# Performance work log

Hardware: AMD Instinct MI355X
Metric: run time of the kernel (lower is better)

## Reference

```python
"""Hybrid decoder block with parallel head groups (Hymba-style integration).

One layer, over all SEQ positions at once:
  h = x + 1/2 * SwiGLU_1(RMSNorm(h))                        (macaron half-step FFN, before mixing)
  u = RMSNorm(h); proj = u @ W_in                           (one combined input projection)
     columns -> [HGRN2 group: q | f | i | g] [short-conv group: B | C | v]
     HGRN2 group : 8 heads x 128, gated linear recurrence with state expansion, chunkwise, causal
     conv group  : y = B * conv_w3(C * v), depthwise causal width-3 convolution, 8 channel groups
  h = h + W_out(concat(groupnorm outputs))                  (one output projection)
  h = h + 1/2 * SwiGLU_2(RMSNorm(h))                        (macaron half-step FFN, after mixing)
  h = h + sigmoid(RMSNorm(h) @ W_pg) * (p[i] @ W_pe)        (per-layer input embedding)
  y = RMSNorm_final(h)
Inputs : x (BATCH, SEQ, D_MODEL), p (DEPTH, BATCH, SEQ, 256), parameters stacked over DEPTH.
Output : (BATCH, SEQ, D_MODEL).
"""
import jax, jax.numpy as jnp
from jax import lax

D_MODEL = 2048
BATCH = 4
SEQ = 2048
DEPTH = 1

PLE_DIM = 256
MIX_W = D_MODEL
HGRN_W = MIX_W // 2
CONV_W = MIX_W - HGRN_W
HGRN_HEAD_DIM = 128
HGRN_HEADS = HGRN_W // HGRN_HEAD_DIM
HGRN_CHUNK = 64
CONV_K = 3
CONV_GROUPS = 8
D_FF = 5632
EPS = 1e-6
MIX_IN = 4 * HGRN_W + 3 * CONV_W
SPLITS = [HGRN_W, 2 * HGRN_W, 3 * HGRN_W, 4 * HGRN_W,
          4 * HGRN_W + CONV_W, 4 * HGRN_W + 2 * CONV_W]


def rms_norm(x, g):
    xf = x.astype(jnp.float32)
    r = lax.rsqrt(jnp.mean(xf * xf, axis=-1, keepdims=True) + EPS)
    return (xf * r).astype(x.dtype) * g


def swiglu(x, w_gate, w_up, w_down):
    return (jax.nn.silu(x @ w_gate) * (x @ w_up)) @ w_down


def hgrn2_chunked(q, f_logit, v, lb):
    """HGRN2 recurrence. q, f_logit, v: (B, S, H, Dh); lb: (H, Dh) lower bound.
    f_t = lb + (1-lb) sigmoid(f_logit_t); k_t = 1 - f_t
    S_t = diag(f_t) S_{t-1} + k_t outer v_t ;  o_t = S_t^T silu(q_t)
    Chunkwise: intra-chunk masked pairwise decays, inter-chunk state carried by scan."""
    bsz, s, h, dh = q.shape
    nc = s // HGRN_CHUNK
    qf = jax.nn.silu(q.astype(jnp.float32))
    f = lb + (1.0 - lb) * jax.nn.sigmoid(f_logit.astype(jnp.float32))
    k = 1.0 - f
    log_f = jnp.log(f)
    vf = v.astype(jnp.float32)

    def to_chunks(a):
        return a.reshape(bsz, nc, HGRN_CHUNK, h, dh).transpose(1, 0, 3, 2, 4)

    qc, kc, vc, lc = to_chunks(qf), to_chunks(k), to_chunks(vf), to_chunks(log_f)
    bc = jnp.cumsum(lc, axis=-2)
    causal = jnp.tril(jnp.ones((HGRN_CHUNK, HGRN_CHUNK), dtype=bool))

    def step(state, xs):
        qx, kx, vx, bx = xs
        rel = bx[..., :, None, :] - bx[..., None, :, :]
        decay = jnp.exp(jnp.where(causal[:, :, None], rel, -jnp.inf))
        scores = jnp.einsum('bhtk,bhsk,bhtsk->bhts', qx, kx, decay)
        o = (jnp.einsum('bhts,bhsv->bhtv', scores, vx)
             + jnp.einsum('bhtk,bhkv->bhtv', qx * jnp.exp(bx), state))
        b_last = bx[..., -1:, :]
        state = (jnp.exp(b_last)[..., 0, :, None] * state
                 + jnp.einsum('bhsk,bhsv->bhkv', kx * jnp.exp(b_last - bx), vx))
        return state, o

    s0 = jnp.zeros((bsz, h, dh, dh), jnp.float32)
    _, o = lax.scan(step, s0, (qc, kc, vc, bc))
    return o.transpose(1, 0, 3, 2, 4).reshape(bsz, s, h, dh).astype(q.dtype)


def short_conv(b_gate, c_gate, v, w_conv):
    """y_t = B_t * sum_j w[j] * (C*v)_{t-2+j}, causal depthwise width-3. Inputs (B,S,Cw), w_conv (3,Cw)."""
    u = c_gate * v
    up = jnp.pad(u, ((0, 0), (CONV_K - 1, 0), (0, 0)))
    s = u.shape[1]
    y = w_conv[0] * up[:, 0:s] + w_conv[1] * up[:, 1:s + 1] + w_conv[2] * up[:, 2:s + 2]
    return b_gate * y


def setup_inputs(seed: int = 0) -> dict:
    key = jax.random.key(seed)
    ks = jax.random.split(key, 24)

    def w(k, shape, fan_in):
        return jax.random.normal(k, shape, jnp.float32) * (fan_in ** -0.5)

    def gain(k, shape):
        return 1.0 + 0.02 * jax.random.normal(k, shape, jnp.float32)

    return {
        "x": jax.random.normal(ks[0], (BATCH, SEQ, D_MODEL), jnp.float32),
        "p": jax.random.normal(ks[1], (DEPTH, BATCH, SEQ, PLE_DIM), jnp.float32),
        "norm_ffn1": gain(ks[2], (DEPTH, D_MODEL)),
        "ffn1_gate": w(ks[3], (DEPTH, D_MODEL, D_FF), D_MODEL),
        "ffn1_up": w(ks[4], (DEPTH, D_MODEL, D_FF), D_MODEL),
        "ffn1_down": w(ks[5], (DEPTH, D_FF, D_MODEL), D_FF),
        "norm_mix": gain(ks[6], (DEPTH, D_MODEL)),
        "w_in": w(ks[7], (DEPTH, D_MODEL, MIX_IN), D_MODEL),
        "conv_w": w(ks[8], (DEPTH, CONV_K, CONV_W), CONV_K),
        "hgrn_lb_logits": jax.random.normal(ks[9], (DEPTH + 1, HGRN_W), jnp.float32),
        "hgrn_norm": gain(ks[10], (DEPTH, HGRN_HEAD_DIM)),
        "conv_norm": gain(ks[11], (DEPTH, CONV_W)),
        "w_out": w(ks[12], (DEPTH, MIX_W, D_MODEL), MIX_W),
        "norm_ffn2": gain(ks[13], (DEPTH, D_MODEL)),
        "ffn2_gate": w(ks[14], (DEPTH, D_MODEL, D_FF), D_MODEL),
        "ffn2_up": w(ks[15], (DEPTH, D_MODEL, D_FF), D_MODEL),
        "ffn2_down": w(ks[16], (DEPTH, D_FF, D_MODEL), D_FF),
        "norm_ple": gain(ks[17], (DEPTH, D_MODEL)),
        "w_ple": w(ks[18], (DEPTH, PLE_DIM, D_MODEL), PLE_DIM),
        "w_ple_gate": w(ks[19], (DEPTH, D_MODEL, D_MODEL), D_MODEL),
        "norm_final": gain(ks[20], (D_MODEL,)),
    }


def reference(x, p, norm_ffn1, ffn1_gate, ffn1_up, ffn1_down, norm_mix, w_in, conv_w,
              hgrn_lb_logits, hgrn_norm, conv_norm, w_out, norm_ffn2, ffn2_gate, ffn2_up,
              ffn2_down, norm_ple, w_ple, w_ple_gate, norm_final):
    bsz, s, _ = x.shape
    lb_all = jnp.cumsum(jax.nn.softmax(hgrn_lb_logits.astype(jnp.float32), axis=0), axis=0)
    h = x
    for i in range(DEPTH):
        h = h + 0.5 * swiglu(rms_norm(h, norm_ffn1[i]), ffn1_gate[i], ffn1_up[i], ffn1_down[i])

        u = rms_norm(h, norm_mix[i])
        proj = u @ w_in[i]
        q, f_logit, v_h, g_h, b_c, c_c, v_c = jnp.split(proj, SPLITS, axis=-1)

        hd = (bsz, s, HGRN_HEADS, HGRN_HEAD_DIM)
        lb = lb_all[i].reshape(HGRN_HEADS, HGRN_HEAD_DIM)
        o_h = hgrn2_chunked(q.reshape(hd), f_logit.reshape(hd), v_h.reshape(hd), lb)
        o_h = rms_norm(o_h, hgrn_norm[i]) * jax.nn.silu(g_h.reshape(hd))
        o_h = o_h.reshape(bsz, s, HGRN_W)

        y_c = short_conv(b_c, c_c, v_c, conv_w[i])
        y_c = rms_norm(y_c.reshape(bsz, s, CONV_GROUPS, CONV_W // CONV_GROUPS),
                       conv_norm[i].reshape(CONV_GROUPS, CONV_W // CONV_GROUPS)).reshape(bsz, s, CONV_W)

        h = h + jnp.concatenate([o_h, y_c], axis=-1) @ w_out[i]

        h = h + 0.5 * swiglu(rms_norm(h, norm_ffn2[i]), ffn2_gate[i], ffn2_up[i], ffn2_down[i])

        gate = jax.nn.sigmoid(rms_norm(h, norm_ple[i]) @ w_ple_gate[i])
        h = h + gate * (p[i] @ w_ple[i])
    return rms_norm(h, norm_final)
```

## Files before the change

### kernel.hip

```cpp
#include <hip/hip_runtime.h>
#include <hip/hip_cooperative_groups.h>
#include <cstdio>
#include <cstdint>
namespace pg8 {
#define PG8_LAS __attribute__((address_space(3)))
typedef unsigned short bf16_t;
typedef short bf16x8 __attribute__((ext_vector_type(8)));
typedef float f32x4 __attribute__((ext_vector_type(4)));
typedef unsigned u32x4 __attribute__((ext_vector_type(4)));
constexpr int BM = 256, BK = 64, HALF = 128, HTB = HALF * BK * 2  , STAGE_BYTES = 8 * HTB, NXCD = 8, WGM = 8;

__host__ __device__ __forceinline__ int lds_byte(int r, int c) { const int st = (r >> 4) * 2 + (c >> 5), rr = r & 15, cc = c & 31, ob = rr * 64 + cc * 2; return st * 1024 + (ob ^ (((ob >> 9) & 1) << 5)); }
__host__ __device__ __forceinline__ void stage_rc(int b, int& R, int& C) { const int st = b / 1024, sb = b % 1024, swz = sb ^ (((sb >> 9) & 1) << 5); R = (st >> 1) * 16 + swz / 64; C = (st & 1) * 32 + (swz % 64) / 2; }
__host__ __device__ __forceinline__ int perm32(int rho) { const int n = rho >> 4, i = rho & 15; return 8 * (i >> 2) + 4 * n + (i & 3); }

struct Unit { int pm, pn; };
struct Gemm { const bf16_t* A; const bf16_t* Bt; int M, N, K; };

struct StaticOrder {
    int nM, nN, nwg, G, c;
    __host__ __device__ void init(int M, int N, int G_, int c_) { nM = M / BM; nN = N / BM; nwg = nM * nN; G = G_; c = c_; }
    __host__ __device__ bool next(int i, Unit& u) const {
        const long L = (long)i * G + c; if (L >= nwg) return false;
        int wgid = (int)L; { const int q = nwg / NXCD, r = nwg % NXCD, xcd = wgid % NXCD, off = wgid / NXCD; wgid = (xcd < r ? xcd * (q + 1) : r * (q + 1) + (xcd - r) * q) + off; }
// ... 57 lines not shown
        PG8_WAIT_V(6); PG8_BAR;
    }
    for (;;) {
        const bool has_next = S.next(ui + 1, nxt);
        const char* nA = has_next ? (const char*)g.A + (size_t)nxt.pm * tstep : cA; const char* nB = has_next ? (const char*)g.Bt + (size_t)nxt.pn * tstep : cB;
        for (int t = 0; t < nt; t += 2) {
            const bool last = (t == nt - 2);
            const char* a1 = cA + (size_t)(t + 1) * kstep;
            const char* a2 = last ? nA : cA + (size_t)(t + 2) * kstep; const char* b2 = last ? nB : cB + (size_t)(t + 2) * kstep;
            const char* a3 = a2 + kstep; const char* b3 = b2 + kstep;
            if (last && has_next) S.a_ready(nxt);
            if constexpr (SP2) {
            PG8_LDB(B0, 0, 0); PG8_LDB(B1, 0, 1); PG8_SCHED; PG8_LDA(At, 0, 0); PG8_STAGE(PG8_SA(1, 1), a1 + hstep, voffA);
            PG8_WAIT_V(8); PG8_WAIT_L(0); PG8_BAR; PG8_MMA(0, 0, At, B0); PG8_MMA(0, 1, At, B1); PG8_BAR; PG8_SCHED;
            PG8_LDA(At, 0, 1); PG8_STAGE(PG8_SB(0, 0), b2, voffB); PG8_STAGE(PG8_SB(0, 1), b2 + hstep, voffB); PG8_STAGE(PG8_SA(0, 0), a2, voffA);
            PG8_WAIT_V(8); PG8_WAIT_L(0); PG8_BAR; PG8_MMA(1, 0, At, B0); PG8_MMA(1, 1, At, B1); PG8_BAR; PG8_SCHED;
            PG8_LDB(B0, 1, 0); PG8_LDB(B1, 1, 1); PG8_SCHED; PG8_LDA(At, 1, 0); PG8_STAGE(PG8_SA(0, 1), a2 + hstep, voffA);
            PG8_WAIT_V(8); PG8_WAIT_L(0); PG8_BAR; PG8_MMA(0, 0, At, B0); PG8_MMA(0, 1, At, B1); PG8_BAR; PG8_SCHED;
            PG8_LDA(At, 1, 1); PG8_STAGE(PG8_SB(1, 0), b3, voffB); PG8_STAGE(PG8_SB(1, 1), b3 + hstep, voffB); PG8_STAGE(PG8_SA(1, 0), a3, voffA);
            PG8_WAIT_V(8); PG8_WAIT_L(0); PG8_BAR; PG8_MMA(1, 0, At, B0); PG8_MMA(1, 1, At, B1); PG8_BAR; PG8_SCHED;
            } else {
            PG8_LDB(B0, 0, 0); PG8_SCHED; PG8_LDA(At, 0, 0); PG8_STAGE(PG8_SA(1, 1), a1 + hstep, voffA);
            PG8_WAIT_L(8); PG8_BAR; PG8_WAIT_L(0); PG8_MMA(0, 0, At, B0); PG8_BAR; PG8_SCHED;
            PG8_LDB(B1, 0, 1); PG8_STAGE(PG8_SB(0, 0), b2, voffB);
            PG8_BAR; PG8_WAIT_L(0); PG8_MMA(0, 1, At, B1); PG8_BAR;
            PG8_LDA(At, 0, 1); PG8_STAGE(PG8_SA(0, 0), a2, voffA);
            PG8_BAR; PG8_WAIT_L(0); PG8_MMA(1, 0, At, B0); PG8_BAR; PG8_SCHED;
            PG8_STAGE(PG8_SB(0, 1), b2 + hstep, voffB);
            PG8_WAIT_V(6); PG8_BAR; PG8_MMA(1, 1, At, B1); PG8_BAR;
            PG8_LDB(B0, 1, 0); PG8_SCHED; PG8_LDA(At, 1, 0); PG8_STAGE(PG8_SA(0, 1), a2 + hstep, voffA);
            PG8_WAIT_L(8); PG8_BAR; PG8_WAIT_L(0); PG8_MMA(0, 0, At, B0); PG8_BAR; PG8_SCHED;
            PG8_LDB(B1, 1, 1); PG8_STAGE(PG8_SB(1, 0), b3, voffB);
            PG8_BAR; PG8_WAIT_L(0); PG8_MMA(0, 1, At, B1); PG8_BAR;
            PG8_LDA(At, 1, 1); PG8_STAGE(PG8_SA(1, 0), a3, voffA);
            PG8_BAR; PG8_WAIT_L(0); PG8_MMA(1, 0, At, B0); PG8_BAR; PG8_SCHED;
            PG8_STAGE(PG8_SB(1, 1), b3 + hstep, voffB);
            PG8_WAIT_V(6); PG8_BAR; PG8_MMA(1, 1, At, B1); PG8_BAR;
            }
        }
        if constexpr (ALIGN_EPI) { if (wr == 0) PG8_BAR; }
        if constexpr (!Epi::AFTER_DRAIN) { E(acc, cur, wr, wc, fr, fq); S.done(cur); }
        if (!has_next) break;
#pragma unroll
        for (int a = 0; a < 2; ++a)
#pragma unroll
            for (int b = 0; b < 2; ++b)
#pragma unroll
                for (int m = 0; m < 4; ++m)
#pragma unroll
                    for (int n = 0; n < 2; ++n) acc[a][b][m][n] = (f32x4){0.f, 0.f, 0.f, 0.f};
        cur = nxt; cA = nA; cB = nB; ++ui;
        if constexpr (ALIGN_EPI) { if (wr == 1) PG8_BAR; }
    }
    PG8_WAIT_V(0);
    if constexpr (!ALIGN_EPI) { if (wr == 0) PG8_BAR; }
    PG8_BAR;
    if constexpr (Epi::AFTER_DRAIN) { E.fused(acc, cur, wr, wc, fr, fq, lds, wid, lane); S.done(cur); }
#undef PG8_SA
#undef PG8_SB
#undef PG8_STAGE
#undef PG8_LDA
#undef PG8_LDB
#undef PG8_MMA
#undef PG8_WAIT_V
#undef PG8_WAIT_L
#undef PG8_BAR
#undef PG8_SCHED
}
}

namespace cg = cooperative_groups;
using pg8::bf16_t; using pg8::bf16x8; using pg8::f32x4; using pg8::u32x4; using pg8::Unit;
__device__ __forceinline__ unsigned cvt_pk_bf16(float lo, float hi) { unsigned r; asm volatile("v_cvt_pk_bf16_f32 %0, %1, %2" : "=v"(r) : "v"(lo), "v"(hi)); return r; }
#define LAS __attribute__((address_space(3)))
typedef unsigned u32x2 __attribute__((ext_vector_type(2)));
typedef float f32x2v __attribute__((ext_vector_type(2)));

constexpr int M_TOK = 8192, DM = 2048, FF = 5632, HW = 1024, CW = 1024, MIXIN = 7168, PLE = 256, SEQ = 2048;
constexpr float EPS = 1e-6f;
constexpr size_t MiB = 1ull << 20;
constexpr size_t WS_W1GU = 0, WS_W1D = 44 * MiB, WS_WIN = 66 * MiB, WS_WOUT = 94 * MiB, WS_W2GU = 102 * MiB, WS_W2D = 146 * MiB,
                 WS_WPG = 168 * MiB, WS_WPE = 176 * MiB, WS_PB = 177 * MiB, WS_XB = 181 * MiB, WS_MIX = 213 * MiB, WS_G = 245 * MiB,
                 WS_QS = 245 * MiB, WS_VH = 261 * MiB, WS_GH = 277 * MiB, WS_BC = 293 * MiB, WS_UC = 309 * MiB, WS_LF = 325 * MiB,
                 WS_S = 357 * MiB, WS_PLE = 245 * MiB, WS_SS = 389 * MiB, WS_DD = 389 * MiB + 512 * 1024, WS_BAR = 390 * MiB + 512 * 1024, WS_END = 391 * MiB, WS_U = 0;
constexpr int LDS_BYTES = 144 * 1024;
constexpr int NPHASE = 12;

__device__ __forceinline__ float bf2f(bf16_t b) { return __uint_as_float(((unsigned)b) << 16); }
__device__ __forceinline__ float bflo(unsigned w) { return __uint_as_float(w << 16); }
__device__ __forceinline__ float bfhi(unsigned w) { return __uint_as_float(w & 0xffff0000u); }
__device__ __forceinline__ float wave_sum(float v) {
#pragma unroll
    for (int o = 1; o < 64; o <<= 1) v += __shfl_xor(v, o);
    return v;
}
__device__ __forceinline__ float fsigmoid(float x) { return __builtin_amdgcn_rcpf(1.0f + __expf(-x)); }
__device__ __forceinline__ float fsilu(float x) { return x * fsigmoid(x); }
__device__ __forceinline__ float rinv_of(float ss) { return rsqrtf(ss * (1.0f / DM) + EPS); }

struct EpiGateUp {
    static constexpr bool PERM = true, AFTER_DRAIN = false;
    bf16_t* G; const float* ss;
    __device__ __forceinline__ void operator()(const f32x4 (&acc)[2][2][4][2], const Unit& u, int wr, int wc, int fr, int fq) const {
        const int row0 = u.pm * 256 + wr * 64 + fr, col0 = u.pn * 128 + wc * 32 + 8 * fq;
#pragma unroll
        for (int ai = 0; ai < 2; ++ai)
#pragma unroll
            for (int m = 0; m < 4; ++m) {
                const int r = row0 + ai * 128 + m * 16; const float ri = rinv_of(ss[r]);
                float v[8];
#pragma unroll
                for (int n = 0; n < 2; ++n)
#pragma unroll
                    for (int j = 0; j < 4; ++j) v[n * 4 + j] = fsilu(acc[ai][0][m][n][j] * ri) * (acc[ai][1][m][n][j] * ri);
                u32x4 w; w.x = cvt_pk_bf16(v[0], v[1]); w.y = cvt_pk_bf16(v[2], v[3]); w.z = cvt_pk_bf16(v[4], v[5]); w.w = cvt_pk_bf16(v[6], v[7]);
                *(u32x4*)(G + (size_t)r * FF + col0) = w;
            }
    }
};
struct EpiResid {
    static constexpr bool PERM = true, AFTER_DRAIN = false;
    const float* R; float* H; bf16_t* XB; float* ss_out; float scale;
    __device__ __forceinline__ void operator()(const f32x4 (&acc)[2][2][4][2], const Unit& u, int wr, int wc, int fr, int fq) const {
        const int row0 = u.pm * 256 + wr * 64 + fr, col0 = u.pn * 256 + wc * 32 + 8 * fq;
#pragma unroll
        for (int ai = 0; ai < 2; ++ai)
#pragma unroll
            for (int m = 0; m < 4; ++m) {
                const int r = row0 + ai * 128 + m * 16; float sq = 0.f;
#pragma unroll
                for (int bj = 0; bj < 2; ++bj) {
                    const size_t off = (size_t)r * DM + col0 + bj * 128;
                    f32x4 v0 = *(const f32x4*)(R + off) + acc[ai][bj][m][0] * scale, v1 = *(const f32x4*)(R + off + 4) + acc[ai][bj][m][1] * scale;
                    *(f32x4*)(H + off) = v0; *(f32x4*)(H + off + 4) = v1;
                    u32x4 w; w.x = cvt_pk_bf16(v0[0], v0[1]); w.y = cvt_pk_bf16(v0[2], v0[3]); w.z = cvt_pk_bf16(v1[0], v1[1]); w.w = cvt_pk_bf16(v1[2], v1[3]);
                    *(u32x4*)(XB + off) = w;
                    sq += (v0[0] * v0[0] + v0[1] * v0[1]) + (v0[2] * v0[2] + v0[3] * v0[3]) + (v1[0] * v1[0] + v1[1] * v1[1]) + (v1[2] * v1[2] + v1[3] * v1[3]);
                }
                sq += __shfl_xor(sq, 16); sq += __shfl_xor(sq, 32);
                if (fq == 0) atomicAdd(ss_out + r, sq);
            }
    }
};
struct EpiMixIn {
    static constexpr bool PERM = true, AFTER_DRAIN = false;
    const float* ss; const float* lbl;
    bf16_t *QS, *UC; float* LF;
    __device__ __forceinline__ void operator()(const f32x4 (&acc)[2][2][4][2], const Unit& u, int wr, int wc, int fr, int fq) const {
        const int row0 = u.pm * 256 + wr * 64 + fr; const int sec = u.pn >> 2;
        if (u.pn >= 20) {
            const int col0 = (u.pn - 20) * 128 + wc * 32 + 8 * fq;
#pragma unroll
            for (int ai = 0; ai < 2; ++ai)
#pragma unroll
                for (int m = 0; m < 4; ++m) {
                    const int r = row0 + ai * 128 + m * 16; const float ri = rinv_of(ss[r]); const float ri2 = ri * ri;
                    float v[8];
#pragma unroll
                    for (int n = 0; n < 2; ++n)
#pragma unroll
                        for (int j = 0; j < 4; ++j) v[n * 4 + j] = acc[ai][0][m][n][j] * acc[ai][1][m][n][j] * ri2;
                    u32x4 w; w.x = cvt_pk_bf16(v[0], v[1]); w.y = cvt_pk_bf16(v[2], v[3]); w.z = cvt_pk_bf16(v[4], v[5]); w.w = cvt_pk_bf16(v[6], v[7]);
                    *(u32x4*)(UC + (size_t)r * CW + col0) = w;
                }
            return;
        }
        const int col0 = (u.pn & 3) * 256 + wc * 32 + 8 * fq;
        if (sec == 1) {
#pragma unroll
            for (int bj = 0; bj < 2; ++bj)
#pragma unroll
                for (int n = 0; n < 2; ++n) {
                    const int c = col0 + bj * 128 + 4 * n; const f32x4 l0 = *(const f32x4*)(lbl + c), l1 = *(const f32x4*)(lbl + 1024 + c);
                    f32x4 lb; lb[0] = fsigmoid(l0[0] - l1[0]); lb[1] = fsigmoid(l0[1] - l1[1]); lb[2] = fsigmoid(l0[2] - l1[2]); lb[3] = fsigmoid(l0[3] - l1[3]);
#pragma unroll
                    for (int ai = 0; ai < 2; ++ai)
#pragma unroll
                        for (int m = 0; m < 4; ++m) {
                            const int r = row0 + ai * 128 + m * 16; const float ri = rinv_of(ss[r]);
                            const f32x4 x = acc[ai][bj][m][n]; f32x4 o;
                            o[0] = __logf(lb[0] + (1.0f - lb[0]) * fsigmoid(x[0] * ri)); o[1] = __logf(lb[1] + (1.0f - lb[1]) * fsigmoid(x[1] * ri));
                            o[2] = __logf(lb[2] + (1.0f - lb[2]) * fsigmoid(x[2] * ri)); o[3] = __logf(lb[3] + (1.0f - lb[3]) * fsigmoid(x[3] * ri));
                            *(f32x4*)(LF + (size_t)r * HW + c) = o;
                        }
                }
            return;
        }
        bf16_t* dst = QS + (size_t)(sec == 0 ? 0 : sec - 1) * ((size_t)M_TOK * HW);
        const bool act = (sec == 0 || sec == 3);
#pragma unroll
        for (int ai = 0; ai < 2; ++ai)
#pragma unroll
            for (int m = 0; m < 4; ++m) {
                const int r = row0 + ai * 128 + m * 16; const float ri = rinv_of(ss[r]);
#pragma unroll
                for (int bj = 0; bj < 2; ++bj) {
                    float v[8];
#pragma unroll
                    for (int n = 0; n < 2; ++n)
#pragma unroll
                        for (int j = 0; j < 4; ++j) { const float x = acc[ai][bj][m][n][j] * ri; v[n * 4 + j] = act ? fsilu(x) : x; }
                    u32x4 w; w.x = cvt_pk_bf16(v[0], v[1]); w.y = cvt_pk_bf16(v[2], v[3]); w.z = cvt_pk_bf16(v[4], v[5]); w.w = cvt_pk_bf16(v[6], v[7]);
                    *(u32x4*)(dst + (size_t)r * HW + col0 + bj * 128) = w;
                }
            }
    }
};
struct EpiStoreBf16 {
    static constexpr bool PERM = true, AFTER_DRAIN = false;
    bf16_t* O;
    __device__ __forceinline__ void operator()(const f32x4 (&acc)[2][2][4][2], const Unit& u, int wr, int wc, int fr, int fq) const {
        const int row0 = u.pm * 256 + wr * 64 + fr, col0 = u.pn * 256 + wc * 32 + 8 * fq;
#pragma unroll
        for (int ai = 0; ai < 2; ++ai)
#pragma unroll
            for (int m = 0; m < 4; ++m) {
                const int r = row0 + ai * 128 + m * 16;
#pragma unroll
                for (int bj = 0; bj < 2; ++bj) {
                    const f32x4 v0 = acc[ai][bj][m][0], v1 = acc[ai][bj][m][1];
                    u32x4 w; w.x = cvt_pk_bf16(v0[0], v0[1]); w.y = cvt_pk_bf16(v0[2], v0[3]); w.z = cvt_pk_bf16(v1[0], v1[1]); w.w = cvt_pk_bf16(v1[2], v1[3]);
                    *(u32x4*)(O + (size_t)r * DM + col0 + bj * 128) = w;
                }
            }
    }
};
struct EpiPleGate {
    static constexpr bool PERM = true, AFTER_DRAIN = false;
    float* H; const bf16_t* P; const float* ss;
    __device__ __forceinline__ void operator()(const f32x4 (&acc)[2][2][4][2], const Unit& u, int wr, int wc, int fr, int fq) const {
        const int row0 = u.pm * 256 + wr * 64 + fr, col0 = u.pn * 256 + wc * 32 + 8 * fq;
#pragma unroll
        for (int ai = 0; ai < 2; ++ai)
#pragma unroll
            for (int m = 0; m < 4; ++m) {
                const int r = row0 + ai * 128 + m * 16; const float ri = rinv_of(ss[r]);
#pragma unroll
                for (int bj = 0; bj < 2; ++bj) {
                    const size_t off = (size_t)r * DM + col0 + bj * 128;
                    const u32x4 pw = *(const u32x4*)(P + off);
                    f32x4 v0 = *(const f32x4*)(H + off), v1 = *(const f32x4*)(H + off + 4);
                    const f32x4 a0 = acc[ai][bj][m][0], a1 = acc[ai][bj][m][1];
                    v0[0] += fsigmoid(a0[0] * ri) * bflo(pw.x); v0[1] += fsigmoid(a0[1] * ri) * bfhi(pw.x);
                    v0[2] += fsigmoid(a0[2] * ri) * bflo(pw.y); v0[3] += fsigmoid(a0[3] * ri) * bfhi(pw.y);
                    v1[0] += fsigmoid(a1[0] * ri) * bflo(pw.z); v1[1] += fsigmoid(a1[1] * ri) * bfhi(pw.z);
                    v1[2] += fsigmoid(a1[2] * ri) * bflo(pw.w); v1[3] += fsigmoid(a1[3] * ri) * bfhi(pw.w);
                    *(f32x4*)(H + off) = v0; *(f32x4*)(H + off + 4) = v1;
                }
            }
    }
};

template <int MODE>
__device__ __forceinline__ void p0_item(const float* W, const float* W2, const float* gain, int K, int N, bf16_t* WT, LAS float* scr, int item, int lane) {
    const int nblk_k = K / 64; const int nb = item / nblk_k, kb = item % nblk_k; const int k0 = 64 * kb, n0 = 32 * nb;
    const float* src = W; int c0 = n0;
    if (MODE == 1) { const int t = n0 >> 8, bj = (n0 >> 7) & 1, c = n0 & 127; src = bj ? W2 : W; c0 = 128 * t + c; }
    if (MODE == 2) { if (n0 >= 5120) { const int tt = n0 - 5120; const int t = tt >> 8, bj = (tt >> 7) & 1, c = tt & 127; c0 = 5120 + 1024 * bj + 128 * t + c; } }
    float v[32], gg[32];
    const float* sp = src + (size_t)(k0 + (lane >> 5)) * N + c0 + (lane & 31);
#pragma unroll
    for (int i = 0; i < 32; ++i) v[i] = sp[(size_t)(2 * i) * N];
    if (gain) {
#pragma unroll
        for (int i = 0; i < 32; ++i) gg[i] = gain[k0 + 2 * i + (lane >> 5)];
#pragma unroll
        for (int i = 0; i < 32; ++i) v[i] *= gg[i];
    }
#pragma unroll
    for (int i = 0; i < 32; ++i) scr[(2 * i + (lane >> 5)) * 33 + (lane & 31)] = v[i];
    asm volatile("s_waitcnt lgkmcnt(0)" ::: "memory");
    const int c = lane & 7;
#pragma unroll
    for (int j = 0; j < 4; ++j) { const int n = (lane >> 3) + 8 * j; const LAS float* s = scr + (8 * c) * 33 + n;
        u32x4 o; o.x = cvt_pk_bf16(s[0 * 33], s[1 * 33]); o.y = cvt_pk_bf16(s[2 * 33], s[3 * 33]); o.z = cvt_pk_bf16(s[4 * 33], s[5 * 33]); o.w = cvt_pk_bf16(s[6 * 33], s[7 * 33]);
        *(u32x4*)(WT + (size_t)(n0 + n) * K + k0 + 8 * c) = o; }
    asm volatile("s_waitcnt lgkmcnt(0)" ::: "memory");
}

struct Args { const float* in[21]; float* out; unsigned char* ws; int ph_lo, ph_hi; };

constexpr int CV_I0 = 32 * 352, CV_I1 = 88 * 64, CV_I2 = 32 * 224, CV_I3 = 32 * 64, CV_I7 = 4 * 64;
constexpr int CV_END = 2 * CV_I0 + 2 * CV_I1 + CV_I2 + 2 * CV_I3 + CV_I7, CV_T1 = CV_END - 10000, CV_T0 = CV_T1 - 10000;
__device__ __forceinline__ void conv_range(const Args& a, LAS unsigned char* lds, int wave, int lane, int lo, int hi, int w0, int nw) {
    unsigned char* ws = a.ws;
    LAS float* scr = (LAS float*)(lds + wave * 16384);
    for (int it = lo + w0; it < hi; it += nw) {
        int r = it;
        if (r < CV_I0) { p0_item<1>(a.in[3], a.in[4], a.in[2], DM, FF, (bf16_t*)(ws + WS_W1GU), scr, r, lane); continue; } r -= CV_I0;
        if (r < CV_I2) { p0_item<2>(a.in[7], nullptr, a.in[6], DM, MIXIN, (bf16_t*)(ws + WS_WIN), scr, r, lane); continue; } r -= CV_I2;
        if (r < CV_I3) { p0_item<0>(a.in[12], nullptr, nullptr, DM, DM, (bf16_t*)(ws + WS_WOUT), scr, r, lane); continue; } r -= CV_I3;
        if (r < CV_I3) { p0_item<0>(a.in[19], nullptr, a.in[17], DM, DM, (bf16_t*)(ws + WS_WPG), scr, r, lane); continue; } r -= CV_I3;
        if (r < CV_I7) { p0_item<0>(a.in[18], nullptr, nullptr, PLE, DM, (bf16_t*)(ws + WS_WPE), scr, r, lane); continue; } r -= CV_I7;
        if (r < CV_I1) { p0_item<0>(a.in[16], nullptr, nullptr, FF, DM, (bf16_t*)(ws + WS_W2D), scr, r, lane); continue; } r -= CV_I1;
        if (r < CV_I0) { p0_item<1>(a.in[14], a.in[15], a.in[13], DM, FF, (bf16_t*)(ws + WS_W2GU), scr, r, lane); continue; } r -= CV_I0;
        p0_item<0>(a.in[5], nullptr, nullptr, FF, DM, (bf16_t*)(ws + WS_W1D), scr, r, lane);
    }
}
__device__ __forceinline__ bool tail_block(int nunits) { const int r = nunits % (int)gridDim.x; return r != 0 && (int)blockIdx.x >= r; }
__device__ __forceinline__ void conv_tail(const Args& a, LAS unsigned char* lds, int wave, int lane, int nunits, int lo, int hi) {
    const int r = nunits % (int)gridDim.x;
    if (r == 0) { conv_range(a, lds, wave, lane, lo, hi, blockIdx.x * 8 + wave, gridDim.x * 8); return; }
    if ((int)blockIdx.x >= r) conv_range(a, lds, wave, lane, lo, hi, ((int)blockIdx.x - r) * 8 + wave, ((int)gridDim.x - r) * 8);
}

__device__ __forceinline__ void phase0(const Args& a, LAS unsigned char* lds, int wave, int lane) {
    unsigned char* ws = a.ws;
    const int gw = blockIdx.x * 8 + wave, NGW = gridDim.x * 8;
    conv_range(a, lds, wave, lane, 0, CV_T0, gw, NGW);
    float* SS = (float*)(ws + WS_SS);
    for (int m = gw; m < M_TOK; m += NGW) {
        const f32x4* xr = (const f32x4*)(a.in[0] + (size_t)m * DM) + lane; u32x2* xb = (u32x2*)((bf16_t*)(ws + WS_XB) + (size_t)m * DM) + lane;
        float s = 0.f;
#pragma unroll
        for (int j = 0; j < 8; ++j) { const f32x4 v = xr[64 * j]; s += (v[0] * v[0] + v[1] * v[1]) + (v[2] * v[2] + v[3] * v[3]);
            u32x2 w; w.x = cvt_pk_bf16(v[0], v[1]); w.y = cvt_pk_bf16(v[2], v[3]); xb[64 * j] = w; }
        s = wave_sum(s);
        if (lane == 0) { SS[m] = s; SS[8192 + m] = 0.f; SS[16384 + m] = 0.f; SS[24576 + m] = 0.f; }
    }
    { const int gt = blockIdx.x * 512 + threadIdx.x, NT = gridDim.x * 512;
      for (int i = gt; i < M_TOK * PLE / 4; i += NT) { const f32x4 v = ((const f32x4*)a.in[1])[i]; u32x2 w; w.x = cvt_pk_bf16(v[0], v[1]); w.y = cvt_pk_bf16(v[2], v[3]); ((u32x2*)(ws + WS_PB))[i] = w; } }
}

constexpr int HP = 136, VP = 72;
constexpr int L_QT = 0, L_QH = L_QT + 64 * HP * 2, L_KA = L_QH + 64 * HP * 2, L_KB = L_KA + 64 * HP * 2, L_ST = L_KB + 32 * HP * 2, L_VT = L_ST + 128 * HP * 2,
              L_P = L_VT + 128 * VP * 2, L_SEG = L_P + 64 * VP * 2, L_PART = L_SEG + 4 * 128 * 4, L_RINV = L_PART + 8 * 64 * 4, L_HEND = L_RINV + 256, L_KT = 0;
static_assert(L_HEND <= LDS_BYTES, "LDS");
#define MFMA16(a, b, c) __builtin_amdgcn_mfma_f32_16x16x32_bf16((a), (b), (c), 0, 0, 0)
__device__ __forceinline__ bf16_t f2bf(float x) { return (bf16_t)(cvt_pk_bf16(x, 0.f) & 0xffffu); }

__device__ __forceinline__ void hgrn_pass_a(const Args& a, LAS unsigned char* lds, int wave, int lane) {
    unsigned char* ws = a.ws;
    const float* LF = (const float*)(ws + WS_LF); const bf16_t* VH = (const bf16_t*)(ws + WS_VH); float* U = (float*)(ws + WS_U); float* Dd = (float*)(ws + WS_DD);
    const int tid = threadIdx.x, k = tid & 127, sg = tid >> 7, fr = lane & 15, fq = lane >> 4;
    LAS bf16_t* VT = (LAS bf16_t*)(lds + L_VT); LAS bf16_t* KT = (LAS bf16_t*)(lds + L_KT); LAS float* SEG = (LAS float*)(lds + L_SEG);
    for (int item = blockIdx.x; item < 1024; item += gridDim.x) {
        const int row0 = (item >> 3) * 64, cb = (item & 7) * 128;
        float lf[16], b[16];
#pragma unroll
        for (int i = 0; i < 16; ++i) lf[i] = LF[(size_t)(row0 + 16 * sg + i) * HW + cb + k];
        u32x4 vv[2];
#pragma unroll
        for (int j = 0; j < 2; ++j) { const int idx = tid + 512 * j; vv[j] = *(const u32x4*)(VH + (size_t)(row0 + (idx >> 4)) * HW + cb + 8 * (idx & 15)); }
        float run = 0.f;
#pragma unroll
        for (int i = 0; i < 16; ++i) { run += lf[i]; b[i] = run; }
        SEG[sg * 128 + k] = run;
        __syncthreads();
        const float s0 = SEG[k], s1 = SEG[128 + k], s2 = SEG[256 + k], s3 = SEG[384 + k];
        const float pre = sg == 0 ? 0.f : (sg == 1 ? s0 : (sg == 2 ? s0 + s1 : s0 + s1 + s2));
        const float blast = s0 + s1 + s2 + s3;
        unsigned pk[8];
#pragma unroll
        for (int i = 0; i < 8; ++i) {
            const float e0 = (1.0f - __expf(lf[2 * i])) * __expf(blast - (pre + b[2 * i])), e1 = (1.0f - __expf(lf[2 * i + 1])) * __expf(blast - (pre + b[2 * i + 1]));
            pk[i] = cvt_pk_bf16(e0, e1); }
        { u32x4 w0, w1; w0.x = pk[0]; w0.y = pk[1]; w0.z = pk[2]; w0.w = pk[3]; w1.x = pk[4]; w1.y = pk[5]; w1.z = pk[6]; w1.w = pk[7];
          *(LAS u32x4*)(KT + k * VP + 16 * sg) = w0; *(LAS u32x4*)(KT + k * VP + 16 * sg + 8) = w1; }
#pragma unroll
        for (int j = 0; j < 2; ++j) { const int idx = tid + 512 * j, s = idx >> 4, v0 = 8 * (idx & 15);
            VT[(v0 + 0) * VP + s] = (bf16_t)(vv[j].x & 0xffffu); VT[(v0 + 1) * VP + s] = (bf16_t)(vv[j].x >> 16);
            VT[(v0 + 2) * VP + s] = (bf16_t)(vv[j].y & 0xffffu); VT[(v0 + 3) * VP + s] = (bf16_t)(vv[j].y >> 16);
            VT[(v0 + 4) * VP + s] = (bf16_t)(vv[j].z & 0xffffu); VT[(v0 + 5) * VP + s] = (bf16_t)(vv[j].z >> 16);
            VT[(v0 + 6) * VP + s] = (bf16_t)(vv[j].w & 0xffffu); VT[(v0 + 7) * VP + s] = (bf16_t)(vv[j].w >> 16); }
        if (sg == 0) Dd[item * 128 + k] = __expf(blast);
        __syncthreads();
        const bf16x8 a0 = *(const LAS bf16x8*)(VT + (16 * wave + fr) * VP + fq * 8), a1 = *(const LAS bf16x8*)(VT + (16 * wave + fr) * VP + 32 + fq * 8);
        float* up = U + (size_t)item * 16384 + (16 * wave + 4 * fq) * 128 + fr;
#pragma unroll
        for (int kt = 0; kt < 8; ++kt) {
            const bf16x8 b0 = *(const LAS bf16x8*)(KT + (16 * kt + fr) * VP + fq * 8), b1 = *(const LAS bf16x8*)(KT + (16 * kt + fr) * VP + 32 + fq * 8);
            f32x4 acc = {0.f, 0.f, 0.f, 0.f};
            acc = MFMA16(a0, b0, acc); acc = MFMA16(a1, b1, acc);
            up[16 * kt] = acc[0]; up[16 * kt + 128] = acc[1]; up[16 * kt + 256] = acc[2]; up[16 * kt + 384] = acc[3];
        }
        __syncthreads();
    }
}

__device__ __forceinline__ void hgrn_scan(const Args& a) {
    unsigned char* ws = a.ws;
    const float* U = (const float*)(ws + WS_U); const float* Dd = (const float*)(ws + WS_DD); bf16_t* SP = (bf16_t*)(ws + WS_S);
    for (int e = (blockIdx.x * 512 + threadIdx.x) * 4; e < 32 * 16384; e += gridDim.x * 512 * 4) {
        const int bh = e >> 14, vk = e & 16383, bb = bh >> 3, h = bh & 7;
        f32x4 S = {0.f, 0.f, 0.f, 0.f};
#pragma unroll 8
// ... 128 lines not shown

__device__ __forceinline__ void phase_final(const Args& a, int wave, int lane) {
    const int gw = blockIdx.x * 8 + wave, NGW = gridDim.x * 8; const float* gF = a.in[20];
    for (int m = gw; m < M_TOK; m += NGW) {
        f32x4* xr = (f32x4*)(a.out + (size_t)m * DM) + lane; f32x4 v[8]; float s = 0.f;
#pragma unroll
        for (int j = 0; j < 8; ++j) { v[j] = xr[64 * j]; s += (v[j][0] * v[j][0] + v[j][1] * v[j][1]) + (v[j][2] * v[j][2] + v[j][3] * v[j][3]); }
        const float ri = rinv_of(wave_sum(s));
#pragma unroll
        for (int j = 0; j < 8; ++j) { const f32x4 g = ((const f32x4*)gF)[64 * j + lane]; xr[64 * j] = v[j] * ri * g; }
    }
}

#define XB_TMO      128
#define XB_XCNT(j)  (256  + 64 * (j))
#define XB_XSUB(j)  (1280 + 64 * (j))
#define XB_XGEN(j)  (2304 + 64 * (j))
#define XB_TOP      3328
#define XB_TOPGEN   3392
#define XCD_BAR_WORDS 3456
#define XB_SPIN_CAP (1u << 18)

__device__ __forceinline__ unsigned xb_ld(unsigned* p)              { return __hip_atomic_load(p, __ATOMIC_RELAXED, __HIP_MEMORY_SCOPE_AGENT); }
__device__ __forceinline__ unsigned xb_add(unsigned* p, unsigned v) { return __hip_atomic_fetch_add(p, v, __ATOMIC_RELAXED, __HIP_MEMORY_SCOPE_AGENT); }
__device__ __forceinline__ unsigned xb_xcc_id() { return (unsigned)__builtin_amdgcn_s_getreg((3 << 11) | 20) & 0xFu; }
#define XB_SPIN(cond, bar) do { unsigned _sp = 0; while (cond) { __builtin_amdgcn_s_sleep(1); \
    if ((++_sp & 255u) == 0u) { if (xb_ld(&(bar)[XB_TMO])) break; if (_sp > XB_SPIN_CAP) { atomicAdd(&(bar)[XB_TMO], 1u); break; } } } } while (0)

struct XcdBarrier {
    unsigned* bar; unsigned x;
    volatile LAS unsigned* st;
};

__device__ __forceinline__ XcdBarrier xcd_barrier_post(unsigned* bar, volatile LAS unsigned* st) {
    XcdBarrier b; b.bar = bar; b.x = xb_xcc_id(); b.st = st;
    if (threadIdx.x == 0) (void)xb_add(&bar[XB_XCNT(b.x)], 1u);
    return b;
}
__device__ __forceinline__ void xcd_barrier_complete(unsigned* bar, unsigned x, unsigned& nloc, unsigned& nx) {
    const unsigned G = gridDim.x * gridDim.y * gridDim.z;
    unsigned sum, cnt, mine, sp = 0u;
    for (;;) {
        sum = 0u; cnt = 0u; mine = 0u;
#pragma unroll
        for (unsigned j = 0; j < 16; ++j) { const unsigned c = xb_ld(&bar[XB_XCNT(j)]); sum += c; cnt += (c > 0u) ? 1u : 0u; mine = (j == x) ? c : mine; }
        if (sum == G) break;
        __builtin_amdgcn_s_sleep(1);
        if ((++sp & 255u) == 0u) { if (xb_ld(&bar[XB_TMO])) break; if (sp > XB_SPIN_CAP) { atomicAdd(&bar[XB_TMO], 1u); break; } }
    }
    nloc = mine > 0u ? mine : 1u; nx = cnt > 0u ? cnt : 1u;
}

__device__ __forceinline__ void xcd_barrier(const XcdBarrier& b) {
    asm volatile("s_waitcnt vmcnt(0)" ::: "memory");
    __syncthreads();
    if (threadIdx.x == 0) {
        unsigned* bar = b.bar;
        __builtin_amdgcn_s_waitcnt(0);
        unsigned nloc = b.st[0], nx = b.st[1];
        if (nloc == 0u) { xcd_barrier_complete(bar, b.x, nloc, nx); b.st[0] = nloc; b.st[1] = nx; }
        const unsigned old = xb_add(&bar[XB_XSUB(b.x)], 1u);
        const unsigned gen = old / nloc;
        if (old + 1u == (gen + 1u) * nloc) {
            __builtin_amdgcn_fence(__ATOMIC_RELEASE, "agent");
            asm volatile("s_waitcnt vmcnt(0)" ::: "memory");
            const unsigned og = xb_add(&bar[XB_TOP], 1u);
            const unsigned tg = og / nx;
            if (og + 1u == (tg + 1u) * nx) xb_add(&bar[XB_TOPGEN], 1u);
            else XB_SPIN(xb_ld(&bar[XB_TOPGEN]) == tg, bar);
            __builtin_amdgcn_fence(__ATOMIC_ACQUIRE, "agent");
            xb_add(&bar[XB_XGEN(b.x)], 1u);
            asm volatile("s_waitcnt vmcnt(0)" ::: "memory");
        } else {
            XB_SPIN(xb_ld(&bar[XB_XGEN(b.x)]) == gen, bar);
            __builtin_amdgcn_fence(__ATOMIC_ACQUIRE, "agent");
            asm volatile("s_waitcnt vmcnt(0)" ::: "memory");
        }
    }
    __syncthreads();
}


template <class Epi>
__device__ __forceinline__ void run_gemm(LAS unsigned char* lds, const bf16_t* A, const bf16_t* Bt, int N, int K, const Epi& E) {
    pg8::Gemm g; g.A = A; g.Bt = Bt; g.M = M_TOK; g.N = N; g.K = K;
    pg8::StaticOrder S; S.init(M_TOK, N, (int)gridDim.x, (int)blockIdx.x);
    pg8::gemm_phase<Epi, pg8::StaticOrder, true, true>(lds, g, S, E);
}

__global__ void __launch_bounds__(512, 2) fwd_kernel(Args a) {
    extern __shared__ __attribute__((aligned(16))) unsigned char lds_raw[];
    LAS unsigned char* lds = (LAS unsigned char*)lds_raw;
    cg::grid_group grid = cg::this_grid();
    volatile LAS unsigned* xst = (volatile LAS unsigned*)(lds + LDS_BYTES - 16);
    if (threadIdx.x < 4) xst[threadIdx.x] = 0u;
    __syncthreads();
    XcdBarrier xbar = xcd_barrier_post((unsigned*)(a.ws + WS_BAR), xst);
    if (a.ph_lo == 0 && a.ph_hi == NPHASE) grid.sync();
    const int tid = threadIdx.x, lane = tid & 63, wave = __builtin_amdgcn_readfirstlane(tid >> 6);
    unsigned char* ws = a.ws;
    float* SS = (float*)(ws + WS_SS);
    bf16_t* XB = (bf16_t*)(ws + WS_XB); bf16_t* G = (bf16_t*)(ws + WS_G); bf16_t* MIX = (bf16_t*)(ws + WS_MIX);
#define PH(i) if (a.ph_lo <= (i) && (i) < a.ph_hi)
#define SYNC(i) if (a.ph_lo <= (i) && (i) + 1 < a.ph_hi) { xcd_barrier(xbar); }
    PH(0) { phase0(a, lds, wave, lane); } SYNC(0)
    PH(1) { EpiGateUp E; E.G = G; E.ss = SS; run_gemm(lds, XB, (const bf16_t*)(ws + WS_W1GU), 2 * FF, DM, E); conv_tail(a, lds, wave, lane, 32 * 44, CV_T1, CV_END); } SYNC(1)
    PH(2) { EpiResid E; E.R = a.in[0]; E.H = a.out; E.XB = XB; E.ss_out = SS + 8192; E.scale = 0.5f; run_gemm(lds, G, (const bf16_t*)(ws + WS_W1D), DM, FF, E); } SYNC(2)
    PH(3) { EpiMixIn E; E.ss = SS + 8192; E.lbl = a.in[9]; E.QS = (bf16_t*)(ws + WS_QS);
            E.UC = (bf16_t*)(ws + WS_UC); E.LF = (float*)(ws + WS_LF); run_gemm(lds, XB, (const bf16_t*)(ws + WS_WIN), MIXIN, DM, E); conv_tail(a, lds, wave, lane, 32 * 28, CV_T0, CV_T1); } SYNC(3)
    PH(4) { hgrn_pass_a(a, lds, wave, lane); } SYNC(4)
    PH(5) { hgrn_scan(a); conv_mixer(a, wave, lane); } SYNC(5)
    PH(6) { hgrn_pass_c(a, lds, wave, lane); } SYNC(6)
    PH(7) { EpiResid E; E.R = a.out; E.H = a.out; E.XB = XB; E.ss_out = SS + 16384; E.scale = 1.0f; run_gemm(lds, MIX, (const bf16_t*)(ws + WS_WOUT), DM, DM, E); } SYNC(7)
    PH(8) { EpiGateUp E; E.G = G; E.ss = SS + 16384; run_gemm(lds, XB, (const bf16_t*)(ws + WS_W2GU), 2 * FF, DM, E); } SYNC(8)
    PH(9) { EpiResid E; E.R = a.out; E.H = a.out; E.XB = XB; E.ss_out = SS + 24576; E.scale = 0.5f; run_gemm(lds, G, (const bf16_t*)(ws + WS_W2D), DM, FF, E); } SYNC(9)
    PH(10) { { EpiStoreBf16 E; E.O = (bf16_t*)(ws + WS_PLE); int kp = PLE; asm volatile("" : "+s"(kp)); run_gemm(lds, (const bf16_t*)(ws + WS_PB), (const bf16_t*)(ws + WS_WPE), DM, kp, E); }
             { EpiPleGate E; E.H = a.out; E.P = (const bf16_t*)(ws + WS_PLE); E.ss = SS + 24576; run_gemm(lds, XB, (const bf16_t*)(ws + WS_WPG), DM, DM, E); } } SYNC(10)
    PH(11) { phase_final(a, wave, lane); }
#undef PH
#undef SYNC
}

#ifndef MK_MULTI
#define MK_MULTI 0
#endif
extern "C" void kernel_launch(void* const* d_in, const int* in_sizes, int n_in, void* d_out, int out_size, void* d_ws, size_t ws_size, hipStream_t stream) {
    static int grid = 0;
    if (grid == 0) {
        if (n_in != 21 || out_size != M_TOK * DM || ws_size < WS_END) { fprintf(stderr, "kernel_launch: unexpected shapes (n_in %d out %d ws %zu need %zu)\n", n_in, out_size, ws_size, (size_t)WS_END); grid = -1; return; }
        int dev = 0, cus = 0, per_cu = 0;
        hipGetDevice(&dev); hipDeviceGetAttribute(&cus, hipDeviceAttributeMultiprocessorCount, dev);
        if (hipFuncSetAttribute((const void*)fwd_kernel, hipFuncAttributeMaxDynamicSharedMemorySize, LDS_BYTES) != hipSuccess) { fprintf(stderr, "kernel_launch: hipFuncSetAttribute failed\n"); grid = -1; return; }
        if (hipOccupancyMaxActiveBlocksPerMultiprocessor(&per_cu, (const void*)fwd_kernel, 512, LDS_BYTES) != hipSuccess || per_cu < 1) { fprintf(stderr, "kernel_launch: occupancy query failed (%d)\n", per_cu); grid = -1; return; }
        grid = cus * per_cu;
    }
    if (grid < 0) return;
    Args a{};
    for (int i = 0; i < 21; ++i) a.in[i] = (const float*)d_in[i];
    a.out = (float*)d_out; a.ws = (unsigned char*)d_ws;
#if MK_MULTI
    for (int p = 0; p < NPHASE; ++p) { a.ph_lo = p; a.ph_hi = p + 1; hipLaunchKernelGGL(fwd_kernel, dim3(grid), dim3(512), LDS_BYTES, stream, a); }
#else
    a.ph_lo = 0; a.ph_hi = NPHASE;
    if (hipMemsetAsync((char*)d_ws + WS_BAR, 0, XCD_BAR_WORDS * 4, stream) != hipSuccess) { fprintf(stderr, "kernel_launch: memset failed\n"); return; }
    void* args[] = {&a};
    hipError_t e = hipLaunchCooperativeKernel((void*)fwd_kernel, dim3(grid), dim3(512), args, LDS_BYTES, stream);
    if (e != hipSuccess) fprintf(stderr, "cooperative launch failed: %s (grid %d)\n", hipGetErrorString(e), grid);
#endif
}
```

Before: 1.663 ms.

## Remap blocks to XCD-aware virtual ids, move PLE GEMM into phase-8 tail, batch epilogue loads

Result: no change. 1.647 ms (-0.9%).

```diff
diff --git a/kernel.hip b/kernel.hip
--- a/kernel.hip
+++ b/kernel.hip
@@ -163,7 +163,7 @@
 constexpr size_t WS_W1GU = 0, WS_W1D = 44 * MiB, WS_WIN = 66 * MiB, WS_WOUT = 94 * MiB, WS_W2GU = 102 * MiB, WS_W2D = 146 * MiB,
                  WS_WPG = 168 * MiB, WS_WPE = 176 * MiB, WS_PB = 177 * MiB, WS_XB = 181 * MiB, WS_MIX = 213 * MiB, WS_G = 245 * MiB,
                  WS_QS = 245 * MiB, WS_VH = 261 * MiB, WS_GH = 277 * MiB, WS_BC = 293 * MiB, WS_UC = 309 * MiB, WS_LF = 325 * MiB,
-                 WS_S = 357 * MiB, WS_PLE = 245 * MiB, WS_SS = 389 * MiB, WS_DD = 389 * MiB + 512 * 1024, WS_BAR = 390 * MiB + 512 * 1024, WS_END = 391 * MiB, WS_U = 0;
+                 WS_S = 357 * MiB, WS_PLE = 0, WS_SS = 389 * MiB, WS_DD = 389 * MiB + 512 * 1024, WS_BAR = 390 * MiB + 512 * 1024, WS_END = 391 * MiB, WS_U = 0;
 constexpr int LDS_BYTES = 144 * 1024;
 constexpr int NPHASE = 12;
 
@@ -202,17 +202,25 @@
 struct EpiResid {
     static constexpr bool PERM = true, AFTER_DRAIN = false;
     const float* R; float* H; bf16_t* XB; float* ss_out; float scale;
-    __device__ __forceinline__ void operator()(const f32x4 (&acc)[2][2][4][2], const Unit& u, int wr, int wc, int fr, int fq) const {
+    __device__ __forceinline__ void operator()(f32x4 (&acc)[2][2][4][2], const Unit& u, int wr, int wc, int fr, int fq) const {
         const int row0 = u.pm * 256 + wr * 64 + fr, col0 = u.pn * 256 + wc * 32 + 8 * fq;
 #pragma unroll
-        for (int ai = 0; ai < 2; ++ai)
+        for (int ai = 0; ai < 2; ++ai) {
+#pragma unroll
+            for (int m = 0; m < 4; ++m)
+#pragma unroll
+                for (int bj = 0; bj < 2; ++bj) {
+                    const size_t off = (size_t)(row0 + ai * 128 + m * 16) * DM + col0 + bj * 128;
+                    acc[ai][bj][m][0] = *(const f32x4*)(R + off) + acc[ai][bj][m][0] * scale; acc[ai][bj][m][1] = *(const f32x4*)(R + off + 4) + acc[ai][bj][m][1] * scale;
+                }
+            asm volatile("" ::: "memory");
 #pragma unroll
             for (int m = 0; m < 4; ++m) {
                 const int r = row0 + ai * 128 + m * 16; float sq = 0.f;
 #pragma unroll
                 for (int bj = 0; bj < 2; ++bj) {
                     const size_t off = (size_t)r * DM + col0 + bj * 128;
-                    f32x4 v0 = *(const f32x4*)(R + off) + acc[ai][bj][m][0] * scale, v1 = *(const f32x4*)(R + off + 4) + acc[ai][bj][m][1] * scale;
+                    const f32x4 v0 = acc[ai][bj][m][0], v1 = acc[ai][bj][m][1];
                     *(f32x4*)(H + off) = v0; *(f32x4*)(H + off + 4) = v1;
                     u32x4 w; w.x = cvt_pk_bf16(v0[0], v0[1]); w.y = cvt_pk_bf16(v0[2], v0[3]); w.z = cvt_pk_bf16(v1[0], v1[1]); w.w = cvt_pk_bf16(v1[2], v1[3]);
                     *(u32x4*)(XB + off) = w;
@@ -221,6 +229,8 @@
                 sq += __shfl_xor(sq, 16); sq += __shfl_xor(sq, 32);
                 if (fq == 0) atomicAdd(ss_out + r, sq);
             }
+            asm volatile("" ::: "memory");
+        }
     }
 };
 struct EpiMixIn {
@@ -309,10 +319,10 @@
 struct EpiPleGate {
     static constexpr bool PERM = true, AFTER_DRAIN = false;
     float* H; const bf16_t* P; const float* ss;
-    __device__ __forceinline__ void operator()(const f32x4 (&acc)[2][2][4][2], const Unit& u, int wr, int wc, int fr, int fq) const {
+    __device__ __forceinline__ void operator()(f32x4 (&acc)[2][2][4][2], const Unit& u, int wr, int wc, int fr, int fq) const {
         const int row0 = u.pm * 256 + wr * 64 + fr, col0 = u.pn * 256 + wc * 32 + 8 * fq;
 #pragma unroll
-        for (int ai = 0; ai < 2; ++ai)
+        for (int ai = 0; ai < 2; ++ai) {
 #pragma unroll
             for (int m = 0; m < 4; ++m) {
                 const int r = row0 + ai * 128 + m * 16; const float ri = rinv_of(ss[r]);
@@ -326,9 +336,19 @@
                     v0[2] += fsigmoid(a0[2] * ri) * bflo(pw.y); v0[3] += fsigmoid(a0[3] * ri) * bfhi(pw.y);
                     v1[0] += fsigmoid(a1[0] * ri) * bflo(pw.z); v1[1] += fsigmoid(a1[1] * ri) * bfhi(pw.z);
                     v1[2] += fsigmoid(a1[2] * ri) * bflo(pw.w); v1[3] += fsigmoid(a1[3] * ri) * bfhi(pw.w);
-                    *(f32x4*)(H + off) = v0; *(f32x4*)(H + off + 4) = v1;
+                    acc[ai][bj][m][0] = v0; acc[ai][bj][m][1] = v1;
                 }
             }
+            asm volatile("" ::: "memory");
+#pragma unroll
+            for (int m = 0; m < 4; ++m)
+#pragma unroll
+                for (int bj = 0; bj < 2; ++bj) {
+                    const size_t off = (size_t)(row0 + ai * 128 + m * 16) * DM + col0 + bj * 128;
+                    *(f32x4*)(H + off) = acc[ai][bj][m][0]; *(f32x4*)(H + off + 4) = acc[ai][bj][m][1];
+                }
+            asm volatile("" ::: "memory");
+        }
     }
 };
 
@@ -378,11 +398,10 @@
         p0_item<0>(a.in[5], nullptr, nullptr, FF, DM, (bf16_t*)(ws + WS_W1D), scr, r, lane);
     }
 }
-__device__ __forceinline__ bool tail_block(int nunits) { const int r = nunits % (int)gridDim.x; return r != 0 && (int)blockIdx.x >= r; }
-__device__ __forceinline__ void conv_tail(const Args& a, LAS unsigned char* lds, int wave, int lane, int nunits, int lo, int hi) {
+__device__ __forceinline__ void conv_tail(const Args& a, LAS unsigned char* lds, int wave, int lane, int nunits, int lo, int hi, int vc) {
     const int r = nunits % (int)gridDim.x;
-    if (r == 0) { conv_range(a, lds, wave, lane, lo, hi, blockIdx.x * 8 + wave, gridDim.x * 8); return; }
-    if ((int)blockIdx.x >= r) conv_range(a, lds, wave, lane, lo, hi, ((int)blockIdx.x - r) * 8 + wave, ((int)gridDim.x - r) * 8);
+    if (r == 0) { conv_range(a, lds, wave, lane, lo, hi, vc * 8 + wave, gridDim.x * 8); return; }
+    if (vc >= r) conv_range(a, lds, wave, lane, lo, hi, (vc - r) * 8 + wave, ((int)gridDim.x - r) * 8);
 }
 
 __device__ __forceinline__ void phase0(const Args& a, LAS unsigned char* lds, int wave, int lane) {
@@ -677,11 +696,17 @@
 
 
 template <class Epi>
-__device__ __forceinline__ void run_gemm(LAS unsigned char* lds, const bf16_t* A, const bf16_t* Bt, int N, int K, const Epi& E) {
+__device__ __forceinline__ void run_gemm(LAS unsigned char* lds, const bf16_t* A, const bf16_t* Bt, int N, int K, const Epi& E, int vc) {
     pg8::Gemm g; g.A = A; g.Bt = Bt; g.M = M_TOK; g.N = N; g.K = K;
-    pg8::StaticOrder S; S.init(M_TOK, N, (int)gridDim.x, (int)blockIdx.x);
+    pg8::StaticOrder S; S.init(M_TOK, N, (int)gridDim.x, vc);
     pg8::gemm_phase<Epi, pg8::StaticOrder, true, true>(lds, g, S, E);
 }
+struct TailOrder {
+    int c, n;
+    __device__ __forceinline__ bool next(int i, Unit& u) const { if (c < 0) return false; const int L = i * n + c; if (L >= 256) return false; u.pm = L >> 3; u.pn = L & 7; return true; }
+    __device__ __forceinline__ void a_ready(const Unit&) const {}
+    __device__ __forceinline__ void done(const Unit&) const {}
+};
 
 __global__ void __launch_bounds__(512, 2) fwd_kernel(Args a) {
     extern __shared__ __attribute__((aligned(16))) unsigned char lds_raw[];
@@ -691,7 +716,17 @@
     if (threadIdx.x < 4) xst[threadIdx.x] = 0u;
     __syncthreads();
     XcdBarrier xbar = xcd_barrier_post((unsigned*)(a.ws + WS_BAR), xst);
+    unsigned* cen = (unsigned*)(a.ws + WS_BAR) + 3584;
+    if (threadIdx.x == 0) xst[2] = xb_add(&cen[64 * xbar.x], 1u);
     if (a.ph_lo == 0 && a.ph_hi == NPHASE) grid.sync();
+    int vc = blockIdx.x;
+    if (a.ph_lo == 0 && a.ph_hi == NPHASE && gridDim.x == 256) {
+        bool even = true;
+#pragma unroll
+        for (int j = 0; j < 8; ++j) even = even && (xb_ld(&cen[64 * j]) == 32u);
+        if (even) vc = (int)xst[2] * 8 + (int)xbar.x;
+    }
+    vc = __builtin_amdgcn_readfirstlane(vc);
     const int tid = threadIdx.x, lane = tid & 63, wave = __builtin_amdgcn_readfirstlane(tid >> 6);
     unsigned char* ws = a.ws;
     float* SS = (float*)(ws + WS_SS);
@@ -699,18 +734,21 @@
 #define PH(i) if (a.ph_lo <= (i) && (i) < a.ph_hi)
 #define SYNC(i) if (a.ph_lo <= (i) && (i) + 1 < a.ph_hi) { xcd_barrier(xbar); }
     PH(0) { phase0(a, lds, wave, lane); } SYNC(0)
-    PH(1) { EpiGateUp E; E.G = G; E.ss = SS; run_gemm(lds, XB, (const bf16_t*)(ws + WS_W1GU), 2 * FF, DM, E); conv_tail(a, lds, wave, lane, 32 * 44, CV_T1, CV_END); } SYNC(1)
-    PH(2) { EpiResid E; E.R = a.in[0]; E.H = a.out; E.XB = XB; E.ss_out = SS + 8192; E.scale = 0.5f; run_gemm(lds, G, (const bf16_t*)(ws + WS_W1D), DM, FF, E); } SYNC(2)
+    PH(1) { EpiGateUp E; E.G = G; E.ss = SS; run_gemm(lds, XB, (const bf16_t*)(ws + WS_W1GU), 2 * FF, DM, E, vc); conv_tail(a, lds, wave, lane, 32 * 44, CV_T1, CV_END, vc); } SYNC(1)
+    PH(2) { EpiResid E; E.R = a.in[0]; E.H = a.out; E.XB = XB; E.ss_out = SS + 8192; E.scale = 0.5f; run_gemm(lds, G, (const bf16_t*)(ws + WS_W1D), DM, FF, E, vc); } SYNC(2)
     PH(3) { EpiMixIn E; E.ss = SS + 8192; E.lbl = a.in[9]; E.QS = (bf16_t*)(ws + WS_QS);
-            E.UC = (bf16_t*)(ws + WS_UC); E.LF = (float*)(ws + WS_LF); run_gemm(lds, XB, (const bf16_t*)(ws + WS_WIN), MIXIN, DM, E); conv_tail(a, lds, wave, lane, 32 * 28, CV_T0, CV_T1); } SYNC(3)
+            E.UC = (bf16_t*)(ws + WS_UC); E.LF = (float*)(ws + WS_LF); run_gemm(lds, XB, (const bf16_t*)(ws + WS_WIN), MIXIN, DM, E, vc); conv_tail(a, lds, wave, lane, 32 * 28, CV_T0, CV_T1, vc); } SYNC(3)
     PH(4) { hgrn_pass_a(a, lds, wave, lane); } SYNC(4)
     PH(5) { hgrn_scan(a); conv_mixer(a, wave, lane); } SYNC(5)
     PH(6) { hgrn_pass_c(a, lds, wave, lane); } SYNC(6)
-    PH(7) { EpiResid E; E.R = a.out; E.H = a.out; E.XB = XB; E.ss_out = SS + 16384; E.scale = 1.0f; run_gemm(lds, MIX, (const bf16_t*)(ws + WS_WOUT), DM, DM, E); } SYNC(7)
-    PH(8) { EpiGateUp E; E.G = G; E.ss = SS + 16384; run_gemm(lds, XB, (const bf16_t*)(ws + WS_W2GU), 2 * FF, DM, E); } SYNC(8)
-    PH(9) { EpiResid E; E.R = a.out; E.H = a.out; E.XB = XB; E.ss_out = SS + 24576; E.scale = 0.5f; run_gemm(lds, G, (const bf16_t*)(ws + WS_W2D), DM, FF, E); } SYNC(9)
-    PH(10) { { EpiStoreBf16 E; E.O = (bf16_t*)(ws + WS_PLE); int kp = PLE; asm volatile("" : "+s"(kp)); run_gemm(lds, (const bf16_t*)(ws + WS_PB), (const bf16_t*)(ws + WS_WPE), DM, kp, E); }
-             { EpiPleGate E; E.H = a.out; E.P = (const bf16_t*)(ws + WS_PLE); E.ss = SS + 24576; run_gemm(lds, XB, (const bf16_t*)(ws + WS_WPG), DM, DM, E); } } SYNC(10)
+    PH(7) { EpiResid E; E.R = a.out; E.H = a.out; E.XB = XB; E.ss_out = SS + 16384; E.scale = 1.0f; run_gemm(lds, MIX, (const bf16_t*)(ws + WS_WOUT), DM, DM, E, vc); } SYNC(7)
+    PH(8) { EpiGateUp E; E.G = G; E.ss = SS + 16384; run_gemm(lds, XB, (const bf16_t*)(ws + WS_W2GU), 2 * FF, DM, E, vc);
+            { const int r = (32 * 44) % (int)gridDim.x; TailOrder T; T.n = (int)gridDim.x - r; T.c = vc - r;
+              EpiStoreBf16 E2; E2.O = (bf16_t*)(ws + WS_PLE); int kp = PLE; asm volatile("" : "+s"(kp));
+              pg8::Gemm g2; g2.A = (const bf16_t*)(ws + WS_PB); g2.Bt = (const bf16_t*)(ws + WS_WPE); g2.M = M_TOK; g2.N = DM; g2.K = kp;
+              pg8::gemm_phase<EpiStoreBf16, TailOrder, true, true>(lds, g2, T, E2); } } SYNC(8)
+    PH(9) { EpiResid E; E.R = a.out; E.H = a.out; E.XB = XB; E.ss_out = SS + 24576; E.scale = 0.5f; run_gemm(lds, G, (const bf16_t*)(ws + WS_W2D), DM, FF, E, vc); } SYNC(9)
+    PH(10) { EpiPleGate E; E.H = a.out; E.P = (const bf16_t*)(ws + WS_PLE); E.ss = SS + 24576; run_gemm(lds, XB, (const bf16_t*)(ws + WS_WPG), DM, DM, E, vc); } SYNC(10)
     PH(11) { phase_final(a, wave, lane); }
 #undef PH
 #undef SYNC
@@ -737,7 +775,7 @@
     for (int p = 0; p < NPHASE; ++p) { a.ph_lo = p; a.ph_hi = p + 1; hipLaunchKernelGGL(fwd_kernel, dim3(grid), dim3(512), LDS_BYTES, stream, a); }
 #else
     a.ph_lo = 0; a.ph_hi = NPHASE;
-    if (hipMemsetAsync((char*)d_ws + WS_BAR, 0, XCD_BAR_WORDS * 4, stream) != hipSuccess) { fprintf(stderr, "kernel_launch: memset failed\n"); return; }
+    if (hipMemsetAsync((char*)d_ws + WS_BAR, 0, 4096 * 4, stream) != hipSuccess) { fprintf(stderr, "kernel_launch: memset failed\n"); return; }
     void* args[] = {&a};
     hipError_t e = hipLaunchCooperativeKernel((void*)fwd_kernel, dim3(grid), dim3(512), args, LDS_BYTES, stream);
     if (e != hipSuccess) fprintf(stderr, "cooperative launch failed: %s (grid %d)\n", hipGetErrorString(e), grid);
```
